# Kernel optimization log

Measured on AMD Instinct MI355X. Metric: run time of the kernel, lower is better.

The kernel has to match this reference:

```python
"""Bidirectional hybrid encoder layer: sandwich-normalised parallel-branch token mixing.

One residual layer (DEPTH=1):
  h   = RMSNorm_pre(x)
  P   = h @ W_in                      (single combined input projection, columns partitioned)
  A   = bidirectional gated DeltaNet (8 heads, centred short conv on q/k/v, per-head decay,
        chunked WY delta rule, one scan per direction with its own decay/beta, directions summed)
        -> per-head RMSNorm * SiLU(z_A) -> W_proj_A (1024 -> D_MODEL)
  B   = bidirectional GLA (4 heads, low-rank data-dependent per-key-channel decay, chunked,
        one scan per direction with its own low-rank gate, directions summed)
        -> per-head RMSNorm * SiLU(g_B) -> W_proj_B (1024 -> D_MODEL)
  m   = sigmoid(gate_A) * A + sigmoid(gate_B) * B      (per-channel input-computed gates)
  out = x + RMSNorm_post(m @ W_out)

Inputs : x (BATCH, SEQ, D_MODEL) float32, plus per-layer parameters stacked on a leading DEPTH axis.
Output : (BATCH, SEQ, D_MODEL).
"""
import math
import jax, jax.numpy as jnp
from jax import lax
import numpy as np

D_MODEL = 1024
BATCH = 8
SEQ = 2048
DEPTH = 1

GDN_HEADS = 8
GDN_HEAD_DIM = 128
GDN_WIDTH = GDN_HEADS * GDN_HEAD_DIM
CONV_K = 5
GLA_HEADS = 4
GLA_KEY_DIM = D_MODEL // 2
GLA_VAL_DIM = D_MODEL
GLA_HEAD_V = GLA_VAL_DIM // GLA_HEADS
GLA_GATE_RANK = 16
GLA_GATE_NORMALIZER = 16.0
CHUNK = 64
NORM_EPS = 1e-6

IN_SIZES = [
    3 * GDN_WIDTH,
    GDN_WIDTH,
    GDN_HEADS,
    GDN_HEADS,
    GDN_HEADS,
    GDN_HEADS,
    GLA_KEY_DIM,
    GLA_KEY_DIM,
    GLA_VAL_DIM,
    GLA_VAL_DIM,
    GLA_GATE_RANK,
    GLA_GATE_RANK,
    D_MODEL,
    D_MODEL,
]
N_IN = int(sum(IN_SIZES))
IN_SPLITS = [int(s) for s in np.cumsum(IN_SIZES)[:-1]]


def rmsnorm(x, w):
    xf = x.astype(jnp.float32)
    y = xf * lax.rsqrt(jnp.mean(xf * xf, axis=-1, keepdims=True) + NORM_EPS)
    return (y * w.astype(jnp.float32)).astype(x.dtype)


def l2norm(x):
    return x * lax.rsqrt(jnp.sum(x * x, axis=-1, keepdims=True) + NORM_EPS)


def to_heads(x, n_heads):
    b, t, _ = x.shape
    return x.reshape(b, t, n_heads, -1).transpose(0, 2, 1, 3)


def from_heads(x):
    return x.transpose(0, 2, 1, 3)


def to_chunks(x):
    b, h, t = x.shape[:3]
    return x.reshape(b, h, t // CHUNK, CHUNK, *x.shape[3:])


def centred_depthwise_conv(x, w):
    c = x.shape[-1]
    return lax.conv_general_dilated(
        x, w[:, None, :].astype(x.dtype), window_strides=(1,),
        padding=[(CONV_K // 2, CONV_K // 2)],
        dimension_numbers=("NWC", "WIO", "NWC"), feature_group_count=c)


def gated_delta_rule(q, k, v, g, beta):
    """Chunked gated delta rule over one direction.
    S_t = a_t S_{t-1} (I - b_t k_t k_t^T) + b_t v_t k_t^T,  o_t = S_t q_t.
    q,k (B,H,T,Dk) l2-normalised; v (B,H,T,Dv); g = log a_t (B,H,T); beta (B,H,T)."""
    bsz, nh, t, dk = q.shape
    dv = v.shape[-1]
    q = to_chunks(q * (dk ** -0.5))
    k = to_chunks(k)
    v = to_chunks(v)
    beta = to_chunks(beta)
    g = jnp.cumsum(to_chunks(g), axis=-1)
    incl = jnp.tril(jnp.ones((CHUNK, CHUNK), dtype=bool))
    strict = jnp.tril(jnp.ones((CHUNK, CHUNK), dtype=bool), -1)
    diff = g[..., :, None] - g[..., None, :]
    decay = jnp.where(incl, jnp.exp(jnp.where(incl, diff, 0.0)), 0.0)
    kb = k * beta[..., None]
    lower = jnp.where(strict, jnp.einsum("bhnid,bhnjd->bhnij", kb, k) * decay, 0.0)
    rhs = jnp.concatenate([v * beta[..., None], kb * jnp.exp(g)[..., None]], axis=-1)
    sol = lax.linalg.triangular_solve(lower, rhs, left_side=True, lower=True,
                                      unit_diagonal=True)
    u, w = sol[..., :dv], sol[..., dv:]
    attn = jnp.einsum("bhnid,bhnjd->bhnij", q, k) * decay
    q_dec = q * jnp.exp(g)[..., None]
    g_last = g[..., -1]
    k_dec = k * jnp.exp(g_last[..., None] - g)[..., None]

    def step(S, inp):
        u_n, w_n, attn_n, qd_n, kd_n, gl_n = inp
        v_new = u_n - jnp.einsum("bhcd,bhde->bhce", w_n, S)
        o = (jnp.einsum("bhcd,bhde->bhce", qd_n, S)
             + jnp.einsum("bhij,bhje->bhie", attn_n, v_new))
        S = S * jnp.exp(gl_n)[..., None, None] + jnp.einsum("bhcd,bhce->bhde", kd_n, v_new)
        return S, o

    xs = tuple(jnp.moveaxis(a, 2, 0) for a in (u, w, attn, q_dec, k_dec, g_last))
    S0 = jnp.zeros((bsz, nh, dk, dv), q.dtype)
    _, o = lax.scan(step, S0, xs)
    return jnp.moveaxis(o, 0, 2).reshape(bsz, nh, t, dv)


def gla_chunked(q, k, v, gk):
    """Chunked gated linear attention over one direction.
    S_t = diag(exp(gk_t)) S_{t-1} + k_t v_t^T,  o_t = S_t^T q_t.
    q,k,gk (B,H,T,Dk); v (B,H,T,Dv)."""
    bsz, nh, t, dk = q.shape
    dv = v.shape[-1]
    q = to_chunks(q * (dk ** -0.5))
    k = to_chunks(k)
    v = to_chunks(v)
    G = jnp.cumsum(to_chunks(gk), axis=3)
    qg = q * jnp.exp(G)
    kg = k * jnp.exp(-G)
    incl = jnp.tril(jnp.ones((CHUNK, CHUNK), dtype=bool))
    attn = jnp.where(incl, jnp.einsum("bhnid,bhnjd->bhnij", qg, kg), 0.0)
    intra = jnp.einsum("bhnij,bhnje->bhnie", attn, v)
    G_last = G[..., -1, :]
    k_dec = k * jnp.exp(G_last[..., None, :] - G)

    def step(S, inp):
        qg_n, kd_n, v_n, gl_n = inp
        o = jnp.einsum("bhcd,bhde->bhce", qg_n, S)
        S = S * jnp.exp(gl_n)[..., :, None] + jnp.einsum("bhcd,bhce->bhde", kd_n, v_n)
        return S, o

    xs = tuple(jnp.moveaxis(a, 2, 0) for a in (qg, k_dec, v, G_last))
    S0 = jnp.zeros((bsz, nh, dk, dv), q.dtype)
    _, inter = lax.scan(step, S0, xs)
    o = jnp.moveaxis(inter, 0, 2) + intra
    return o.reshape(bsz, nh, t, dv)


def flip_t(a):
    return jnp.flip(a, axis=2)


def hybrid_layer(x, ln_pre_w, w_in, conv_w, a_log_fwd, a_log_bwd, dt_bias_fwd, dt_bias_bwd,
                 gdn_norm_w, w_proj_gdn, gk_w2_fwd, gk_b2_fwd, gk_w2_bwd, gk_b2_bwd,
                 gla_norm_w, w_proj_gla, w_out, ln_post_w):
    f32 = jnp.float32
    h = rmsnorm(x, ln_pre_w)
    proj = h @ w_in
    (qkv_a, z_a, a_f, a_b, b_f, b_b, q_b, k_b, v_b, g_b,
     r_f, r_b, gate_a, gate_b) = jnp.split(proj, IN_SPLITS, axis=-1)

    qkv_a = jax.nn.silu(centred_depthwise_conv(qkv_a, conv_w)).astype(f32)
    q_a, k_a, v_a = jnp.split(qkv_a, 3, axis=-1)
    q_a = l2norm(to_heads(q_a, GDN_HEADS))
    k_a = l2norm(to_heads(k_a, GDN_HEADS))
    v_a = to_heads(v_a, GDN_HEADS)
    lg_f = (-jnp.exp(a_log_fwd.astype(f32)) * jax.nn.softplus(a_f.astype(f32) + dt_bias_fwd.astype(f32))).transpose(0, 2, 1)
    lg_b = (-jnp.exp(a_log_bwd.astype(f32)) * jax.nn.softplus(a_b.astype(f32) + dt_bias_bwd.astype(f32))).transpose(0, 2, 1)
    beta_f = jax.nn.sigmoid(b_f.astype(f32)).transpose(0, 2, 1)
    beta_b = jax.nn.sigmoid(b_b.astype(f32)).transpose(0, 2, 1)
    o_a = (gated_delta_rule(q_a, k_a, v_a, lg_f, beta_f)
           + flip_t(gated_delta_rule(flip_t(q_a), flip_t(k_a), flip_t(v_a),
                                     flip_t(lg_b), flip_t(beta_b))))
    o_a = rmsnorm(from_heads(o_a), gdn_norm_w)
    o_a = o_a * jax.nn.silu(z_a.astype(f32)).reshape(o_a.shape)
    y_a = o_a.reshape(x.shape[0], x.shape[1], GDN_WIDTH).astype(x.dtype) @ w_proj_gdn

    q_bh = to_heads(q_b.astype(f32), GLA_HEADS)
    k_bh = to_heads(k_b.astype(f32), GLA_HEADS)
    v_bh = to_heads(v_b.astype(f32), GLA_HEADS)
    gk_f = jax.nn.log_sigmoid((r_f @ gk_w2_fwd + gk_b2_fwd).astype(f32)) / GLA_GATE_NORMALIZER
    gk_b = jax.nn.log_sigmoid((r_b @ gk_w2_bwd + gk_b2_bwd).astype(f32)) / GLA_GATE_NORMALIZER
    gk_f = to_heads(gk_f, GLA_HEADS)
    gk_b = to_heads(gk_b, GLA_HEADS)
    o_b = (gla_chunked(q_bh, k_bh, v_bh, gk_f)
           + flip_t(gla_chunked(flip_t(q_bh), flip_t(k_bh), flip_t(v_bh), flip_t(gk_b))))
    o_b = rmsnorm(from_heads(o_b), gla_norm_w)
    o_b = o_b * jax.nn.silu(g_b.astype(f32)).reshape(o_b.shape)
    y_b = o_b.reshape(x.shape[0], x.shape[1], GLA_VAL_DIM).astype(x.dtype) @ w_proj_gla

    merged = jax.nn.sigmoid(gate_a) * y_a + jax.nn.sigmoid(gate_b) * y_b
    out = merged @ w_out
    return x + rmsnorm(out, ln_post_w)


def setup_inputs(seed: int = 0) -> dict:
    key = jax.random.key(seed)
    ks = jax.random.split(key, 20)
    L, D = DEPTH, D_MODEL

    def nrm(k, shape, scale):
        return jax.random.normal(k, shape, jnp.float32) * scale

    def dt_bias(k):
        u = jax.random.uniform(k, (L, GDN_HEADS), jnp.float32)
        dt = jnp.exp(u * (math.log(0.1) - math.log(0.001)) + math.log(0.001))
        return dt + jnp.log(-jnp.expm1(-dt))

    def a_log(k):
        return jnp.log(jax.random.uniform(k, (L, GDN_HEADS), jnp.float32, 1.0, 16.0))

    return {
        "x": nrm(ks[0], (BATCH, SEQ, D), 1.0),
        "ln_pre_w": 1.0 + nrm(ks[1], (L, D), 0.02),
        "w_in": nrm(ks[2], (L, D, N_IN), D ** -0.5),
        "conv_w": nrm(ks[3], (L, CONV_K, 3 * GDN_WIDTH), CONV_K ** -0.5),
        "a_log_fwd": a_log(ks[4]),
        "a_log_bwd": a_log(ks[5]),
        "dt_bias_fwd": dt_bias(ks[6]),
        "dt_bias_bwd": dt_bias(ks[7]),
        "gdn_norm_w": 1.0 + nrm(ks[8], (L, GDN_HEAD_DIM), 0.02),
        "w_proj_gdn": nrm(ks[9], (L, GDN_WIDTH, D), GDN_WIDTH ** -0.5),
        "gk_w2_fwd": nrm(ks[10], (L, GLA_GATE_RANK, GLA_KEY_DIM), GLA_GATE_RANK ** -0.5),
        "gk_b2_fwd": nrm(ks[11], (L, GLA_KEY_DIM), 0.01),
        "gk_w2_bwd": nrm(ks[12], (L, GLA_GATE_RANK, GLA_KEY_DIM), GLA_GATE_RANK ** -0.5),
        "gk_b2_bwd": nrm(ks[13], (L, GLA_KEY_DIM), 0.01),
        "gla_norm_w": 1.0 + nrm(ks[14], (L, GLA_HEAD_V), 0.02),
        "w_proj_gla": nrm(ks[15], (L, GLA_VAL_DIM, D), GLA_VAL_DIM ** -0.5),
        "w_out": nrm(ks[16], (L, D, D), D ** -0.5),
        "ln_post_w": 1.0 + nrm(ks[17], (L, D), 0.02),
    }


def reference(x, ln_pre_w, w_in, conv_w, a_log_fwd, a_log_bwd, dt_bias_fwd, dt_bias_bwd,
              gdn_norm_w, w_proj_gdn, gk_w2_fwd, gk_b2_fwd, gk_w2_bwd, gk_b2_bwd,
              gla_norm_w, w_proj_gla, w_out, ln_post_w):
    h = x
    for l in range(DEPTH):
        h = hybrid_layer(h, ln_pre_w[l], w_in[l], conv_w[l], a_log_fwd[l], a_log_bwd[l],
                         dt_bias_fwd[l], dt_bias_bwd[l], gdn_norm_w[l], w_proj_gdn[l],
                         gk_w2_fwd[l], gk_b2_fwd[l], gk_w2_bwd[l], gk_b2_bwd[l],
                         gla_norm_w[l], w_proj_gla[l], w_out[l], ln_post_w[l])
    return h
```

## Files before the change

### kernel.hip

```cpp
#include <hip/hip_runtime.h>
#include <cstdio>
#include <cstdint>

#define GAS __attribute__((address_space(1)))
#define LAS __attribute__((address_space(3)))
typedef unsigned short bf16;
typedef unsigned v4u __attribute__((ext_vector_type(4)));
typedef unsigned v2u __attribute__((ext_vector_type(2)));
typedef float f32x4 __attribute__((ext_vector_type(4)));
#define LDS_WAIT() asm volatile("s_waitcnt lgkmcnt(0)" ::: "memory")

constexpr int BATCH = 8, SEQ = 2048, D = 1024, M = BATCH * SEQ, NIN = 9280;
constexpr float EPS = 1e-6f;
constexpr size_t MiB = 1 << 20;
constexpr int SRC_QKVA = 0, SRC_ZA = 3072, SRC_AF = 4096, SRC_QB = 4128, SRC_KB = 4640, SRC_VB = 5152, SRC_GB = 6176, SRC_RF = 7200, SRC_GA = 7232, SRC_GBm = 8256;

__device__ __forceinline__ unsigned f2bf(float f) { unsigned u = __builtin_bit_cast(unsigned, f); return (u + 0x7fffu + ((u >> 16) & 1u)) >> 16; }
__device__ __forceinline__ unsigned pk2(float lo, float hi) { return f2bf(lo) | (f2bf(hi) << 16); }
__device__ __forceinline__ float bf2f(unsigned short b) { return __builtin_bit_cast(float, (unsigned)b << 16); }
__device__ __forceinline__ float bflo(unsigned w) { return __builtin_bit_cast(float, w << 16); }
__device__ __forceinline__ float bfhi(unsigned w) { return __builtin_bit_cast(float, w & 0xffff0000u); }
__device__ __forceinline__ float sigmoidf_(float x) { return 1.0f / (1.0f + __expf(-x)); }
__device__ __forceinline__ float siluf_(float x) { return x / (1.0f + __expf(-x)); }
__device__ __forceinline__ float wave_sum(float v) {
// ... 681 lines not shown
#pragma unroll
        for (int pp = 0; pp < 16; ++pp) {
            const LAS float* rr = (const LAS float*)(lds + L_R) + (pg * 16 + pp) * 32;
            float xf = bf_, xb = bb_;
#pragma unroll
            for (int i4 = 0; i4 < 4; ++i4) { const f32x4 a = *(const LAS f32x4*)(rr + 4 * i4), b = *(const LAS f32x4*)(rr + 16 + 4 * i4);
                xf += a.x * wf[4 * i4] + a.y * wf[4 * i4 + 1] + a.z * wf[4 * i4 + 2] + a.w * wf[4 * i4 + 3];
                xb += b.x * wb[4 * i4] + b.y * wb[4 * i4 + 1] + b.z * wb[4 * i4 + 2] + b.w * wb[4 * i4 + 3]; }
            lf[pp] = logsig2(xf) * (1.f / 16.f); lb[pp] = logsig2(xb) * (1.f / 16.f);
        }
#pragma unroll
        for (int pp = 1; pp < 16; ++pp) lf[pp] += lf[pp - 1];
#pragma unroll
        for (int pp = 14; pp >= 0; --pp) lb[pp] += lb[pp + 1];
        LAS float* tot = (LAS float*)(lds + L_TOT);
        tot[pg * 128 + dd] = lf[15]; tot[512 + pg * 128 + dd] = lb[0];
        LBAR();
        float offf = 0.f, offb = 0.f, glf = 0.f, glb = 0.f;
#pragma unroll
        for (int g = 0; g < 4; ++g) { const float tf = tot[g * 128 + dd], tb = tot[512 + g * 128 + dd]; glf += tf; glb += tb; if (g < pg) offf += tf; if (g > pg) offb += tb; }
        const float eglf = __builtin_amdgcn_exp2f(glf), eglb = __builtin_amdgcn_exp2f(glb);
        if (pg == 0) { float* sc = (float*)(blob + B_SC); sc[dd] = eglf; sc[128 + dd] = eglb; }
#pragma unroll
        for (int pp = 0; pp < 16; ++pp) {
            const int o = (pg * 16 + pp) * QS_ + dd * 2;
            const float qv = bf2f(*(const LAS unsigned short*)(lds + L_QGF + o)) * QSCALE, kv = bf2f(*(const LAS unsigned short*)(lds + L_KGF + o));
            const float ef = __builtin_amdgcn_exp2f(lf[pp] + offf), eb = __builtin_amdgcn_exp2f(lb[pp] + offb);
            const float rf = __builtin_amdgcn_rcpf(ef), rb = __builtin_amdgcn_rcpf(eb);
            *(LAS unsigned short*)(lds + L_QGF + o) = (unsigned short)(pkbf(qv * ef, 0.f) & 0xffffu);
            *(LAS unsigned short*)(lds + L_KGF + o) = (unsigned short)(pkbf(kv * rf, 0.f) & 0xffffu);
            *(LAS unsigned short*)(lds + L_KDF + o) = (unsigned short)(pkbf(kv * rf * eglf, 0.f) & 0xffffu);
            *(LAS unsigned short*)(lds + L_QGB + o) = (unsigned short)(pkbf(qv * eb, 0.f) & 0xffffu);
            *(LAS unsigned short*)(lds + L_KGB + o) = (unsigned short)(pkbf(kv * rb, 0.f) & 0xffffu);
            *(LAS unsigned short*)(lds + L_KDB + o) = (unsigned short)(pkbf(kv * rb * eglb, 0.f) & 0xffffu);
        }
    }
    LBAR();
    { const int un = unit + G; if (un < nunits) GLA_PREFETCH(un); }
    if (w < 4) {
        const int rt = w >> 1, ct = w & 1, r = lane & 31, hh = lane >> 5;
        f32x16 af = zero16(), ab = zero16();
        if (rt >= ct) { const LAS unsigned char* ia = lds + L_QGF + (32 * rt + r) * QS_ + 16 * hh; const LAS unsigned char* ib = lds + L_KGF + (32 * ct + r) * QS_ + 16 * hh;
#pragma unroll
            for (int ks = 0; ks < 8; ++ks) af = MFMA32(*(const LAS bf16x8*)(ia + 32 * ks), *(const LAS bf16x8*)(ib + 32 * ks), af); }
        if (rt <= ct) { const LAS unsigned char* ia = lds + L_QGB + (32 * rt + r) * QS_ + 16 * hh; const LAS unsigned char* ib = lds + L_KGB + (32 * ct + r) * QS_ + 16 * hh;
#pragma unroll
            for (int ks = 0; ks < 8; ++ks) ab = MFMA32(*(const LAS bf16x8*)(ia + 32 * ks), *(const LAS bf16x8*)(ib + 32 * ks), ab); }
        const int j = 32 * ct + r;
#pragma unroll
        for (int reg = 0; reg < 16; ++reg) { const int i = 32 * rt + (reg & 3) + 8 * (reg >> 2) + 4 * hh;
            const float val = (i >= j ? af[reg] : 0.f) + (i <= j ? ab[reg] : 0.f);
            *(LAS unsigned short*)(lds + L_AS + i * AS_ + j * 2) = (unsigned short)(pkbf(val, 0.f) & 0xffffu); }
    } else {
        for (int blk = w - 4; blk < 64; blk += 4) {
            const int wh = blk >> 4, b = blk & 15; v4u f; int off;
            if (wh == 0)      { f = gdn::frag_rm_perm(lds + L_QGF, QS_, b >> 3, b & 7, lane); off = B_QGF; }
            else if (wh == 1) { f = gdn::frag_rm_perm(lds + L_QGB, QS_, b >> 3, b & 7, lane); off = B_QGB; }
            else if (wh == 2) { f = frag_tr_nat(lds + L_KDF, QS_, 32 * (b >> 2), b & 3, lane); off = B_KDTF; }
            else              { f = frag_tr_nat(lds + L_KDB, QS_, 32 * (b >> 2), b & 3, lane); off = B_KDTB; }
            *(v4u*)(blob + off + b * 1024 + lane * 16) = f;
        }
    }
    LBAR();
    {
        const int ct = w, r = lane & 31, hh = lane >> 5;
        f32x16 o[2] = {zero16(), zero16()};
#pragma unroll
        for (int ks = 0; ks < 4; ++ks) {
            const v4u fb = frag_tr_nat(lds + L_V, VS_, 32 * ct, ks, lane);
            *(v4u*)(blobB + B_VB + (ct * 4 + ks) * 1024 + lane * 16) = fb;
            const bf16x8 bfr = __builtin_bit_cast(bf16x8, fb);
#pragma unroll
            for (int rt = 0; rt < 2; ++rt) o[rt] = MFMA32(*(const LAS bf16x8*)(lds + L_AS + (32 * rt + r) * AS_ + (16 * ks + 8 * hh) * 2), bfr, o[rt]);
        }
        unsigned long long* ip = (unsigned long long*)(blobB + B_INTRA) + (size_t)ct * 512 + lane;
#pragma unroll
        for (int rt = 0; rt < 2; ++rt)
#pragma unroll
            for (int g = 0; g < 4; ++g) ip[(rt * 4 + g) * 64] = (unsigned long long)pkbf(o[rt][4 * g], o[rt][4 * g + 1]) | ((unsigned long long)pkbf(o[rt][4 * g + 2], o[rt][4 * g + 3]) << 32);
    }
    LBAR();
  }
#undef GLA_PREFETCH
}

struct GlaChainArgs {
    const unsigned char* blobA;
    const unsigned char* blobB;
    unsigned char* stg;
    unsigned* flag;
    int nseq, flags;
};
namespace gla { constexpr int CB_Y = 17408, CB_BUF = 66560, CB_END = 2 * CB_BUF; }
__device__ __forceinline__ void gla_chain_unit(LAS unsigned char* lds, const GlaChainArgs& A, int item) {
    using namespace gla;
    int tid_l = threadIdx.x; asm volatile("" : "+v"(tid_l));
    const int tid = tid_l, lane = tid & 63, w = __builtin_amdgcn_readfirstlane(tid >> 6);
    const int hh = lane >> 5;
    const int c = item & 1, h = (item >> 1) & 3, sq = item >> 3; const int flags = A.flags;
    const size_t unit0 = (size_t)(sq * 4 + h) * NCH;
    f32x16 S[4];
#pragma unroll
    for (int t = 0; t < 4; ++t) S[t] = zero16();
    unsigned long long pwn[8]; bool have = false; unsigned fnext = 0u;
#define GLA_ISSUE(s_, buf_) do { if (!(flags & 4)) { const int n_ = c ? NCH - 1 - (s_) : (s_); const unsigned char* bl_ = A.blobA + (unit0 + n_) * BLOBA; const unsigned char* bb_ = A.blobB + (unit0 + n_) * BLOBB; \
        LAS unsigned char* d_ = lds + (buf_) * CB_BUF; glds_blocks(d_, bl_ + (c ? B_QGB : B_QGF), 16, w, 8, lane); if (w == 7) glds_blocks(d_ + 16384, bl_ + B_SC, 1, 0, 1, lane); \
        glds_blocks(d_ + CB_Y, bl_ + (c ? B_KDTB : B_KDTF), 16, w, 8, lane); glds_blocks(d_ + CB_Y + 16384, bb_ + B_VB, 32, w, 8, lane); } } while (0)
    GLA_ISSUE(0, 0);
    __syncthreads();
    for (int s = 0; s < NCH; ++s) {
        const int n = c ? NCH - 1 - s : s;
        unsigned long long* sp = (unsigned long long*)(A.stg + (unit0 + n) * 32768) + (size_t)w * 512 + lane;
        unsigned* fl = A.flag + (unit0 + n) * 8 + w;
        unsigned long long pw[8];
        if (s >= NCH / 2 && !(flags & 1)) {
            if (have) {
#pragma unroll
                for (int i = 0; i < 8; ++i) pw[i] = pwn[i];
            } else {
                for (unsigned sp_ = 0; __builtin_amdgcn_readfirstlane((int)__hip_atomic_load(fl, __ATOMIC_RELAXED, __HIP_MEMORY_SCOPE_AGENT)) == 0 && sp_ < CHAIN_SPIN_CAP; ++sp_) __builtin_amdgcn_s_sleep(2);
#pragma unroll
                for (int i = 0; i < 8; ++i) pw[i] = __hip_atomic_load(sp + i * 64, __ATOMIC_RELAXED, __HIP_MEMORY_SCOPE_AGENT);
            }
        }
        have = false;
        if (s + 1 >= NCH / 2 && s + 1 < NCH && !(flags & 1) && __builtin_amdgcn_readfirstlane((int)fnext) != 0) {
            const int n1 = c ? NCH - 2 - s : s + 1; const unsigned long long* sp1 = (const unsigned long long*)(A.stg + (unit0 + n1) * 32768) + (size_t)w * 512 + lane;
#pragma unroll
            for (int i = 0; i < 8; ++i) pwn[i] = __hip_atomic_load(sp1 + i * 64, __ATOMIC_RELAXED, __HIP_MEMORY_SCOPE_AGENT);
            have = true;
        }
        if (s + 2 >= NCH / 2 && s + 2 < NCH && !(flags & 1)) { const int n2 = c ? NCH - 3 - s : s + 2; fnext = __hip_atomic_load(A.flag + (unit0 + n2) * 8 + w, __ATOMIC_RELAXED, __HIP_MEMORY_SCOPE_AGENT); }
        if (s + 1 < NCH) GLA_ISSUE(s + 1, (s + 1) & 1);
        const LAS unsigned char* X = lds + (s & 1) * CB_BUF; const LAS unsigned char* Y = X + CB_Y;
        const LAS float* EG = (const LAS float*)(X + 16384) + c * 128;
        bf16x8 sb[8];
#pragma unroll
        for (int t = 0; t < 4; ++t) { sb[2 * t] = pack8(S[t], 0); sb[2 * t + 1] = pack8(S[t], 1); }
        f32x16 o[2] = {zero16(), zero16()};
        {   constexpr int R = 6; bf16x8 ring[R];
#pragma unroll
            for (int i = 0; i < R; ++i) ring[i] = lds_frag(X, i, lane);
#pragma unroll
            for (int i = 0; i < 16; ++i) { o[i >> 3] = MFMA32(ring[i % R], sb[i & 7], o[i >> 3]); if (i + R < 16) ring[i % R] = lds_frag(X, i + R, lane); __builtin_amdgcn_sched_barrier(0); }
        }
        if (!(flags & 1)) {
            if (s < NCH / 2) {
#pragma unroll
                for (int rt = 0; rt < 2; ++rt)
#pragma unroll
                    for (int g = 0; g < 4; ++g) __hip_atomic_store(sp + (rt * 4 + g) * 64, (unsigned long long)pkbf(o[rt][4 * g], o[rt][4 * g + 1]) | ((unsigned long long)pkbf(o[rt][4 * g + 2], o[rt][4 * g + 3]) << 32), __ATOMIC_RELAXED, __HIP_MEMORY_SCOPE_AGENT);
            } else {
#pragma unroll
                for (int rt = 0; rt < 2; ++rt)
#pragma unroll
                    for (int g = 0; g < 4; ++g) { const unsigned plo = (unsigned)pw[rt * 4 + g], phi = (unsigned)(pw[rt * 4 + g] >> 32);
                        __hip_atomic_store(sp + (rt * 4 + g) * 64, (unsigned long long)pkbf(o[rt][4 * g] + bflo(plo), o[rt][4 * g + 1] + bfhi(plo)) | ((unsigned long long)pkbf(o[rt][4 * g + 2] + bflo(phi), o[rt][4 * g + 3] + bfhi(phi)) << 32), __ATOMIC_RELAXED, __HIP_MEMORY_SCOPE_AGENT); }
            }
        }
        {
            bf16x8 bfr[4];
#pragma unroll
            for (int ks = 0; ks < 4; ++ks) bfr[ks] = lds_frag(Y + 16384, w * 4 + ks, lane);
#pragma unroll
            for (int t = 0; t < 4; ++t)
#pragma unroll
                for (int g = 0; g < 4; ++g) { const f32x4 ev = *(const LAS f32x4*)(EG + 32 * t + 8 * g + 4 * hh);
                    S[t][4 * g] *= ev.x; S[t][4 * g + 1] *= ev.y; S[t][4 * g + 2] *= ev.z; S[t][4 * g + 3] *= ev.w; }
            constexpr int R = 5; bf16x8 ring[R];
#pragma unroll
            for (int i = 0; i < R; ++i) ring[i] = lds_frag(Y, i, lane);
#pragma unroll
            for (int i = 0; i < 16; ++i) { S[i >> 2] = MFMA32(ring[i % R], bfr[i & 3], S[i >> 2]); if (i + R < 16) ring[i % R] = lds_frag(Y, i + R, lane); __builtin_amdgcn_sched_barrier(0); }
        }
        if (!(flags & 1)) { asm volatile("s_waitcnt vmcnt(0)" ::: "memory"); if (lane == 0) __hip_atomic_store(fl, s < NCH / 2 ? 1u : 2u, __ATOMIC_RELAXED, __HIP_MEMORY_SCOPE_AGENT); }
        __syncthreads();
    }
#undef GLA_ISSUE
}

template <int NC, bool S16>
__device__ __forceinline__ void p4_unit(LAS unsigned char* lds, const unsigned char* slot, const unsigned char* intra, const bf16* zg, const float* nw, bf16* out, const unsigned* done) {
    int tid_l = threadIdx.x; asm volatile("" : "+v"(tid_l));
    const int tid = tid_l, lane = tid & 63, w = __builtin_amdgcn_readfirstlane(tid >> 6), r = lane & 31, hh = lane >> 5;
    constexpr int ST = NC * 2 + 16, NB = (NC / 32) * 8, CPR = NC / 8;
    if (done) {
        for (unsigned sp_ = 0; sp_ < (1u << 22); ++sp_) { const unsigned f = lane < 8 ? __hip_atomic_load(done + lane, __ATOMIC_RELAXED, __HIP_MEMORY_SCOPE_AGENT) : 2u; if (__all(f == 2u)) break; __builtin_amdgcn_s_sleep(8); }
    }
    for (int b = w; b < NB; b += 8) {
        const unsigned long long v = __hip_atomic_load((const unsigned long long*)slot + b * 64 + lane, __ATOMIC_RELAXED, __HIP_MEMORY_SCOPE_AGENT);
        float x0 = bflo((unsigned)v), x1 = bfhi((unsigned)v), x2 = bflo((unsigned)(v >> 32)), x3 = bfhi((unsigned)(v >> 32));
        if (intra) { const unsigned long long iv = ((const unsigned long long*)intra)[b * 64 + lane];
            x0 += bflo((unsigned)iv); x1 += bfhi((unsigned)iv); x2 += bflo((unsigned)(iv >> 32)); x3 += bfhi((unsigned)(iv >> 32)); }
        int row, col;
        if (S16) { row = 16 * (b & 3) + 4 * (lane >> 4); col = 16 * (b >> 2) + (lane & 15); }
        else { row = 32 * ((b >> 2) & 1) + 8 * (b & 3) + 4 * hh; col = 32 * (b >> 3) + r; }
        LAS unsigned char* p = lds + row * ST + col * 2;
        const unsigned a = pkbf(x0, x1), bq = pkbf(x2, x3);
        *(LAS unsigned short*)p = (unsigned short)(a & 0xffffu); *(LAS unsigned short*)(p + ST) = (unsigned short)(a >> 16);
        *(LAS unsigned short*)(p + 2 * ST) = (unsigned short)(bq & 0xffffu); *(LAS unsigned short*)(p + 3 * ST) = (unsigned short)(bq >> 16);
    }
    __syncthreads();
#pragma unroll
    for (int it = 0; it < (64 * CPR) / 512; ++it) {
        const int idx = it * 512 + tid, row = idx / CPR, ch = idx % CPR;
        const v4u xw = *(const LAS v4u*)(lds + row * ST + ch * 16);
        float x[8] = {bflo(xw.x), bfhi(xw.x), bflo(xw.y), bfhi(xw.y), bflo(xw.z), bfhi(xw.z), bflo(xw.w), bfhi(xw.w)};
        float ss = 0.f;
#pragma unroll
        for (int i = 0; i < 8; ++i) ss += x[i] * x[i];
        ss = row16_sum(ss);
        if (NC == 256) ss += __shfl_xor(ss, 16);
        const float rstd = 1.0f / sqrtf(ss * (1.0f / NC) + EPS);
        f32x4 w0 = *(const f32x4*)(nw + ch * 8), w1 = *(const f32x4*)(nw + ch * 8 + 4);
        if (zg) { const v4u zw = *(const v4u*)(zg + (size_t)row * 1024 + ch * 8);
            const float z[8] = {bflo(zw.x), bfhi(zw.x), bflo(zw.y), bfhi(zw.y), bflo(zw.z), bfhi(zw.z), bflo(zw.w), bfhi(zw.w)};
            w0.x *= z[0] * __builtin_amdgcn_rcpf(1.0f + __expf(-z[0])); w0.y *= z[1] * __builtin_amdgcn_rcpf(1.0f + __expf(-z[1])); w0.z *= z[2] * __builtin_amdgcn_rcpf(1.0f + __expf(-z[2])); w0.w *= z[3] * __builtin_amdgcn_rcpf(1.0f + __expf(-z[3]));
            w1.x *= z[4] * __builtin_amdgcn_rcpf(1.0f + __expf(-z[4])); w1.y *= z[5] * __builtin_amdgcn_rcpf(1.0f + __expf(-z[5])); w1.z *= z[6] * __builtin_amdgcn_rcpf(1.0f + __expf(-z[6])); w1.w *= z[7] * __builtin_amdgcn_rcpf(1.0f + __expf(-z[7])); }
        v4u o; o.x = pkbf(x[0] * rstd * w0.x, x[1] * rstd * w0.y); o.y = pkbf(x[2] * rstd * w0.z, x[3] * rstd * w0.w); o.z = pkbf(x[4] * rstd * w1.x, x[5] * rstd * w1.y); o.w = pkbf(x[6] * rstd * w1.z, x[7] * rstd * w1.w);
        *(v4u*)(out + (size_t)row * 1024 + ch * 8) = o;
    }
    __syncthreads();
}
#define XB_TMO      128
#define XB_XCNT(j)  (256  + 64 * (j))
#define XB_XSUB(j)  (1280 + 64 * (j))
#define XB_XGEN(j)  (2304 + 64 * (j))
#define XB_TOP      3328
#define XB_TOPGEN   3392
#define XCD_BAR_WORDS 3456
#define XB_SPIN_CAP (1u << 18)

__device__ __forceinline__ unsigned xb_ld(unsigned* p)              { return __hip_atomic_load(p, __ATOMIC_RELAXED, __HIP_MEMORY_SCOPE_AGENT); }
__device__ __forceinline__ unsigned xb_add(unsigned* p, unsigned v) { return __hip_atomic_fetch_add(p, v, __ATOMIC_RELAXED, __HIP_MEMORY_SCOPE_AGENT); }
__device__ __forceinline__ unsigned xb_xcc_id() { return (unsigned)__builtin_amdgcn_s_getreg((3 << 11) | 20) & 0xFu; }
#define XB_SPIN(cond, bar) do { unsigned _sp = 0; while (cond) { __builtin_amdgcn_s_sleep(1); \
    if ((++_sp & 255u) == 0u) { if (xb_ld(&(bar)[XB_TMO])) break; if (_sp > XB_SPIN_CAP) { atomicAdd(&(bar)[XB_TMO], 1u); break; } } } } while (0)

struct XcdBarrier {
    unsigned* bar; unsigned x;
    volatile LAS unsigned* st;
};

__device__ __forceinline__ XcdBarrier xcd_barrier_post(unsigned* bar, volatile LAS unsigned* st) {
    XcdBarrier b; b.bar = bar; b.x = xb_xcc_id(); b.st = st;
    if (threadIdx.x == 0) (void)xb_add(&bar[XB_XCNT(b.x)], 1u);
    return b;
}
__device__ __forceinline__ void xcd_barrier_complete(unsigned* bar, unsigned x, unsigned& nloc, unsigned& nx) {
    const unsigned G = gridDim.x * gridDim.y * gridDim.z;
    unsigned sum, cnt, mine, sp = 0u;
    for (;;) {
        sum = 0u; cnt = 0u; mine = 0u;
#pragma unroll
        for (unsigned j = 0; j < 16; ++j) { const unsigned c = xb_ld(&bar[XB_XCNT(j)]); sum += c; cnt += (c > 0u) ? 1u : 0u; mine = (j == x) ? c : mine; }
        if (sum == G) break;
        __builtin_amdgcn_s_sleep(1);
        if ((++sp & 255u) == 0u) { if (xb_ld(&bar[XB_TMO])) break; if (sp > XB_SPIN_CAP) { atomicAdd(&bar[XB_TMO], 1u); break; } }
    }
    nloc = mine > 0u ? mine : 1u; nx = cnt > 0u ? cnt : 1u;
}

__device__ __forceinline__ void xcd_barrier(const XcdBarrier& b) {
    asm volatile("s_waitcnt vmcnt(0)" ::: "memory");
    __syncthreads();
    if (threadIdx.x == 0) {
        unsigned* bar = b.bar;
        __builtin_amdgcn_s_waitcnt(0);
        unsigned nloc = b.st[0], nx = b.st[1];
        if (nloc == 0u) { xcd_barrier_complete(bar, b.x, nloc, nx); b.st[0] = nloc; b.st[1] = nx; }
        const unsigned old = xb_add(&bar[XB_XSUB(b.x)], 1u);
        const unsigned gen = old / nloc;
        if (old + 1u == (gen + 1u) * nloc) {
            __builtin_amdgcn_fence(__ATOMIC_RELEASE, "agent");
            asm volatile("s_waitcnt vmcnt(0)" ::: "memory");
            const unsigned og = xb_add(&bar[XB_TOP], 1u);
            const unsigned tg = og / nx;
            if (og + 1u == (tg + 1u) * nx) xb_add(&bar[XB_TOPGEN], 1u);
            else XB_SPIN(xb_ld(&bar[XB_TOPGEN]) == tg, bar);
            __builtin_amdgcn_fence(__ATOMIC_ACQUIRE, "agent");
            xb_add(&bar[XB_XGEN(b.x)], 1u);
            asm volatile("s_waitcnt vmcnt(0)" ::: "memory");
        } else {
            XB_SPIN(xb_ld(&bar[XB_XGEN(b.x)]) == gen, bar);
            __builtin_amdgcn_fence(__ATOMIC_ACQUIRE, "agent");
            asm volatile("s_waitcnt vmcnt(0)" ::: "memory");
        }
    }
    __syncthreads();
}
__device__ __forceinline__ void transpose_item(const float* W, int ldw, int src_col0, int K, int ncols, bf16* WT, int dst_row0, LAS float* scr, int item, int lane) {
    asm volatile("" : "+v"(lane));
    const int nblk = ncols / 32, kb = item / nblk, nb = item % nblk, k0 = 64 * kb, n0 = 32 * nb;
#pragma unroll 8
    for (int i = 0; i < 32; ++i) { const int kk = 2 * i + (lane >> 5); scr[kk * 33 + (lane & 31)] = W[(size_t)(k0 + kk) * ldw + src_col0 + n0 + (lane & 31)]; }
    LDS_WAIT();
    const int c = lane & 7;
#pragma unroll
    for (int j = 0; j < 4; ++j) { const int n = (lane >> 3) + 8 * j; const LAS float* s = scr + (8 * c) * 33 + n;
        v4u o; o.x = pk2(s[0 * 33], s[1 * 33]); o.y = pk2(s[2 * 33], s[3 * 33]); o.z = pk2(s[4 * 33], s[5 * 33]); o.w = pk2(s[6 * 33], s[7 * 33]);
        *(v4u*)(WT + (size_t)(dst_row0 + n0 + n) * K + k0 + 8 * c) = o; }
    LDS_WAIT();
}
__device__ __forceinline__ void h_rows(const float* x, const float* w, bf16* h, int nrows, int gw, int ngw, int lane) {
    asm volatile("" : "+v"(lane));
    for (int m = gw; m < nrows; m += ngw) {
        const f32x4* xr = (const f32x4*)(x + (size_t)m * D) + lane; f32x4 v[4]; float s = 0.f;
#pragma unroll
        for (int j = 0; j < 4; ++j) { v[j] = xr[64 * j]; s += (v[j].x * v[j].x + v[j].y * v[j].y) + (v[j].z * v[j].z + v[j].w * v[j].w); }
        const float rstd = 1.0f / sqrtf(wave_sum(s) * (1.f / D) + EPS);
        unsigned long long* o8 = (unsigned long long*)(h + (size_t)m * D) + lane;
#pragma unroll
        for (int j = 0; j < 4; ++j) { const f32x4 ww = ((const f32x4*)w)[lane + 64 * j];
            o8[64 * j] = (unsigned long long)pkbf(v[j].x * rstd * ww.x, v[j].y * rstd * ww.y) | ((unsigned long long)pkbf(v[j].z * rstd * ww.z, v[j].w * rstd * ww.w) << 32); }
    }
}
__device__ __forceinline__ void h_rows_tiles(const float* x, const float* w, const pg8::Gemm& gt, int nrows, int gw, int ngw, int lane) {
    asm volatile("" : "+v"(lane));
    for (int m = gw; m < nrows; m += ngw) {
        const f32x4* xr = (const f32x4*)(x + (size_t)m * D) + lane; f32x4 v[4]; float s = 0.f;
#pragma unroll
        for (int j = 0; j < 4; ++j) { v[j] = xr[64 * j]; s += (v[j].x * v[j].x + v[j].y * v[j].y) + (v[j].z * v[j].z + v[j].w * v[j].w); }
        const float rstd = 1.0f / sqrtf(wave_sum(s) * (1.f / D) + EPS);
        unsigned long long* o8 = (unsigned long long*)(gt.atile(m >> 8, (size_t)256 * D * 2) + (size_t)(m & 255) * D * 2) + lane;
#pragma unroll
        for (int j = 0; j < 4; ++j) { const f32x4 ww = ((const f32x4*)w)[lane + 64 * j];
            o8[64 * j] = (unsigned long long)pkbf(v[j].x * rstd * ww.x, v[j].y * rstd * ww.y) | ((unsigned long long)pkbf(v[j].z * rstd * ww.z, v[j].w * rstd * ww.w) << 32); }
    }
}
__device__ __forceinline__ void final_rows(const float* x, const float* pre, const float* w, float* out, int nrows, int gw, int ngw, int lane) {
    asm volatile("" : "+v"(lane));
    for (int m = gw; m < nrows; m += ngw) {
        const f32x4* pr = (const f32x4*)(pre + (size_t)m * D) + lane; const f32x4* xr = (const f32x4*)(x + (size_t)m * D) + lane; f32x4 v[4]; float s = 0.f;
#pragma unroll
        for (int j = 0; j < 4; ++j) { v[j] = pr[64 * j]; s += (v[j].x * v[j].x + v[j].y * v[j].y) + (v[j].z * v[j].z + v[j].w * v[j].w); }
        const float rstd = 1.0f / sqrtf(wave_sum(s) * (1.f / D) + EPS);
        f32x4* orow = (f32x4*)(out + (size_t)m * D) + lane;
#pragma unroll
        for (int j = 0; j < 4; ++j) { const f32x4 ww = ((const f32x4*)w)[lane + 64 * j]; const f32x4 xv = xr[64 * j]; orow[64 * j] = xv + v[j] * rstd * ww; }
    }
}
__device__ __forceinline__ void small_unit(LAS unsigned char* lds, const bf16* h, const bf16* wsm, float* out, int unit) {
    int tid_l = threadIdx.x; asm volatile("" : "+v"(tid_l));
    const int tid = tid_l, lane = tid & 63, w = __builtin_amdgcn_readfirstlane(tid >> 6), r = lane & 31, hh = lane >> 5;
    const int rt = (w >> 1) & 1, ct = w & 1, kh = w >> 2;
    const bf16* ap = h + (size_t)(unit * 64 + 32 * rt + r) * D + kh * 512 + 8 * hh;
    const bf16* bp = wsm + (size_t)(32 * ct + r) * D + kh * 512 + 8 * hh;
    f32x16 acc = zero16();
#pragma unroll 8
    for (int ks = 0; ks < 32; ++ks) acc = MFMA32(*(const bf16x8*)(ap + 16 * ks), *(const bf16x8*)(bp + 16 * ks), acc);
    LAS float* red = (LAS float*)lds + (w & 3) * 1024 + lane;
    if (kh == 1) {
#pragma unroll
        for (int i = 0; i < 16; ++i) red[i * 64] = acc[i]; }
    __syncthreads();
    if (kh == 0) {
        float* op = out + (size_t)(unit * 64 + 32 * rt + 4 * hh) * 64 + 32 * ct + r;
#pragma unroll
        for (int i = 0; i < 16; ++i) op[((i & 3) + 8 * (i >> 2)) * 64] = acc[i] + red[i * 64]; }
    __syncthreads();
}

constexpr int NG = 2, MG = M / NG, NSEQG = BATCH / NG;
constexpr size_t KiB = 1024;
constexpr size_t WS_CTL = 0  , WS_WTIN = 320 * KiB, WS_WTA = WS_WTIN + 18560 * KiB, WS_WTB = WS_WTA + 2 * MiB, WS_WTO = WS_WTB + 2 * MiB, WS_SMALL = WS_WTO + 2 * MiB  ,
    WS_Z = WS_SMALL + 2 * MiB  , WS_PG = WS_Z + 16 * MiB  , WS_GBLOB = WS_PG + 80 * MiB  , WS_LBLOBB = WS_GBLOB + 98 * MiB  , WS_END = WS_LBLOBB + 32 * MiB;
static_assert(WS_END <= 256 * MiB, "workspace");
constexpr size_t WS_GATES = WS_GBLOB  , WS_M1 = WS_GATES + 64 * MiB  , WS_MERGED = WS_M1 + 32 * MiB  , WS_PRE = WS_MERGED + 32 * MiB  ;
static_assert(WS_PRE + 1 * MiB <= WS_END, "overlays");
constexpr size_t HT_TILE = 256 * 1024 * 2, WS_H0 = WS_WTIN, WS_H1 = WS_PG + (size_t)NSEQG * 4 * NCH * gla::BLOBA, WS_H2 = WS_SMALL, WS_H3 = WS_END;
constexpr int HT1 = 24, HT2 = 55, HT3 = 59;
static_assert(((size_t)NSEQG * 4 * NCH * gla::BLOBA) % HT_TILE == 0 && WS_H1 + (HT2 - HT1) * HT_TILE <= WS_PG + 3 * ((size_t)MG * 2048) && HT1 * HT_TILE <= (size_t)6144 * 2048 && (HT3 - HT2) * HT_TILE <= 2 * MiB && WS_H3 + (64 - HT3) * HT_TILE <= 256 * MiB, "h tiles");
constexpr size_t PGMAT = (size_t)MG * 1024 * 2;
static_assert((size_t)NSEQG * 4 * NCH * gla::BLOBA <= 3 * PGMAT && (size_t)NSEQG * 4 * NCH * 32768 <= PGMAT && (size_t)NSEQG * 8 * NCH * 16384 <= PGMAT, "overlays");
static_assert((size_t)NSEQG * 8 * NCH * gdn::BLOB <= 98 * MiB && (size_t)NSEQG * 4 * NCH * gla::BLOBB <= 32 * MiB, "blobs");
constexpr int LDS_BYTES = 160 * 1024, LDS_BAR = LDS_BYTES - 16;
static_assert(gla::L_END <= LDS_BAR && gdn::L_END <= LDS_BAR && gdn::C_END <= LDS_BAR && gla::CB_END <= LDS_BAR && pg8::STAGE_BYTES <= LDS_BAR, "LDS");
constexpr int N_PHASES = 12;

struct MegaArgs { const float* in[18]; float* out; unsigned char* ws; int ph_lo, ph_hi; };

__global__ void __launch_bounds__(512, 2) mega(MegaArgs a) {
    extern __shared__ __attribute__((aligned(16))) unsigned char lds_raw[];
    LAS unsigned char* lds = (LAS unsigned char*)lds_raw;
    const int tid = threadIdx.x, lane = tid & 63, wave = __builtin_amdgcn_readfirstlane(tid >> 6);
    const int G = gridDim.x, bid = blockIdx.x, gw = bid * 8 + wave, ngw = G * 8;
    unsigned char* ws = a.ws;
    const float* x = a.in[0]; const float* ln_pre_w = a.in[1]; const float* w_in = a.in[2]; const float* conv_w = a.in[3];
    if (tid < 4) ((LAS unsigned*)(lds + LDS_BAR))[tid] = 0u;
    __syncthreads();
    XcdBarrier bar = xcd_barrier_post((unsigned*)(ws + WS_CTL), (volatile LAS unsigned*)(lds + LDS_BAR));
    const int lo = a.ph_lo, hi = a.ph_hi;
#define IN(k) (lo <= (k) && (k) < hi)
#define SEAM(k) do { if (IN(k) && IN((k) + 1)) xcd_barrier(bar); } while (0)
#ifndef PROBE_REPEAT
#define PROBE_REPEAT 0
#endif
#ifndef PROBE_FLAGS
#define PROBE_FLAGS 0
#endif
#define PH(k) if (IN(k)) for (int rep_ = 0; rep_ <= ((PROBE_REPEAT >> (k)) & 1); ++rep_)
#define REPBAR() do { if (rep_) xcd_barrier(bar); } while (0)
    bf16* WT_IN = (bf16*)(ws + WS_WTIN); bf16* WT_A = (bf16*)(ws + WS_WTA); bf16* WT_B = (bf16*)(ws + WS_WTB); bf16* WT_O = (bf16*)(ws + WS_WTO);
    bf16* PG = (bf16*)(ws + WS_PG); float* SMALL = (float*)(ws + WS_SMALL);
    bf16* ORAWA = (bf16*)a.out; bf16* ORAWB = (bf16*)a.out + (size_t)M * 1024;
    pg8::Gemm gh{(const bf16*)(ws + WS_H0), WT_IN + (size_t)6144 * D, M, 3072, D, 0, (const bf16*)(ws + WS_H1), (const bf16*)(ws + WS_H2), (const bf16*)(ws + WS_H3), HT1, HT2, HT3};

    PH(0) { REPBAR();
        LAS float* scr = (LAS float*)lds + wave * (64 * 33);
        constexpr int NSEG = 8;
        const int sdst[NSEG] = {0, 1024, 4096, 5120, 6144, 7168, 9216, 9248}, ssrc[NSEG] = {SRC_ZA, SRC_QKVA, SRC_QB, SRC_VB, SRC_GB, SRC_GA, SRC_AF, SRC_RF}, sn[NSEG] = {1024, 3072, 1024, 1024, 1024, 2048, 32, 32};
#pragma unroll
        for (int sgi = 0; sgi < NSEG; ++sgi) { const int nit = 16 * (sn[sgi] / 32);
            for (int it = gw; it < nit; it += ngw) transpose_item(w_in, NIN, ssrc[sgi], D, sn[sgi], WT_IN, sdst[sgi], scr, it, lane); }
        for (int it = gw; it < 512; it += ngw) transpose_item(a.in[9], D, 0, D, D, WT_A, 0, scr, it, lane);
        for (int it = gw; it < 512; it += ngw) transpose_item(a.in[15], D, 0, D, D, WT_B, 0, scr, it, lane);
        for (int it = gw; it < 512; it += ngw) transpose_item(a.in[16], D, 0, D, D, WT_O, 0, scr, it, lane);
        h_rows(x, ln_pre_w, ORAWB + (size_t)MG * 1024, MG, gw, ngw, lane);
    }
    SEAM(0);
#ifdef PROBE_BARRIERS
    for (int i = 0; i < PROBE_BARRIERS; ++i) xcd_barrier(bar);
#endif
    for (int g = 0; g < NG; ++g) {
        const int pb = 1 + 4 * g;
        const size_t r0 = (size_t)g * MG;
        const bf16* hsrc = (g == 0 ? ORAWB : ORAWA) + (size_t)MG * 1024;
        PH(pb) { REPBAR();
            for (int u = bid; u < MG / 64; u += G) small_unit(lds, hsrc, WT_IN + (size_t)9216 * D, SMALL, u);
            pg8::Gemm gm{hsrc, WT_IN, MG, 6144, D, 0}; pg8::StaticOrder S; S.init(MG, 6144, G, bid);
            pg8::EpiBf16 E{(bf16*)(ws + WS_Z), 1024, 1024, (size_t)MG * 1024};
            pg8::gemm_phase<pg8::EpiBf16, pg8::StaticOrder, true, true>(lds, gm, S, E);
        }
        SEAM(pb);
        PH(pb + 1) { REPBAR();
            GdnPrepArgs pa{PG, PG + (size_t)MG * 1024, PG + (size_t)2 * MG * 1024, SMALL, conv_w, a.in[4], a.in[5], a.in[6], a.in[7], ws + WS_GBLOB, NSEQG, rep_ ? PROBE_FLAGS : 0};
            gdn_prep_phase(lds, pa, bid, G, ws + WS_CTL + 300 * KiB);
        }
        SEAM(pb + 1);
        PH(pb + 2) { REPBAR();
            GlaPrepArgs pa{PG + (size_t)3 * MG * 1024, PG + (size_t)4 * MG * 1024, SMALL, a.in[10], a.in[11], a.in[12], a.in[13], ws + WS_PG, ws + WS_LBLOBB, NSEQG, 0};
            gla_prep_phase(lds, pa, bid, G);
        }
        SEAM(pb + 2);
        PH(pb + 3) { REPBAR();
            constexpr int NGI = NSEQG * 8 * 2, NLI = NSEQG * 4 * 2;
            unsigned* gflag = (unsigned*)(ws + WS_CTL + 32 * KiB) + (size_t)g * (NSEQG * 8 * NCH * 8); unsigned* lflag = (unsigned*)(ws + WS_CTL + 96 * KiB) + (size_t)g * (NSEQG * 4 * NCH * 8);
            if (rep_) { gflag += 32 * 1024; lflag += 32 * 1024; }
            if (bid < NGI) { if (!(rep_ && (PROBE_FLAGS & 16))) { GdnChainArgs ca{ws + WS_GBLOB, ws + WS_PG + 4 * PGMAT, gflag, NSEQG, rep_ ? PROBE_FLAGS : 0}; gdn_chain_unit(lds, ca, bid); } }
            else if (bid < NGI + NLI) { if (!(rep_ && (PROBE_FLAGS & 32))) { GlaChainArgs ca{ws + WS_PG, ws + WS_LBLOBB, ws + WS_PG + 3 * PGMAT, lflag, NSEQG, rep_ ? PROBE_FLAGS : 0}; gla_chain_unit(lds, ca, bid - NGI); } }
            else if (!rep_) {
                const int wk = bid - NGI - NLI, nwk = G - NGI - NLI;
                if (g == 0) h_rows(x + (size_t)MG * D, ln_pre_w, ORAWA + (size_t)MG * 1024, MG, wk * 8 + wave, nwk * 8, lane);
                if (g == NG - 1) h_rows_tiles(x, ln_pre_w, gh, M, wk * 8 + wave, nwk * 8, lane);
                constexpr int NPG = NSEQG * 8, NPL = NSEQG * 4;
                for (int j = wk; j < NCH * (NPG + NPL); j += nwk) {
                    const int rk = j / (NPG + NPL), idx = j % (NPG + NPL), n = (rk & 1) ? (NCH / 2 - 1 - (rk >> 1)) : (NCH / 2 + (rk >> 1));
                    if (idx < NPG) { const int u = idx * NCH + n, hd = idx % 8, sq = idx / 8;
                        p4_unit<128, true>(lds, ws + WS_PG + 4 * PGMAT + (size_t)u * 16384, nullptr, (const bf16*)(ws + WS_Z) + ((size_t)sq * SEQ + n * CHUNK) * 1024 + hd * 128, a.in[8], ORAWA + (r0 + (size_t)sq * SEQ + n * CHUNK) * 1024 + hd * 128, gflag + (size_t)u * 8); }
                    else { const int pi = idx - NPG, u = pi * NCH + n, hd = pi % 4, sq = pi / 4;
                        p4_unit<256, false>(lds, ws + WS_PG + 3 * PGMAT + (size_t)u * 32768, ws + WS_LBLOBB + (size_t)u * gla::BLOBB + gla::B_INTRA, nullptr, a.in[14], ORAWB + (r0 + (size_t)sq * SEQ + n * CHUNK) * 1024 + hd * 256, lflag + (size_t)u * 8); }
                }
            }
        }
        SEAM(pb + 3);
    }
    PH(9) { REPBAR();
        const pg8::Gemm& gm = gh; pg8::StaticOrder S; S.init(M, 3072, G, bid);
        if (rep_ == 0) { pg8::EpiP1b E{ORAWB, (bf16*)(ws + WS_GATES), (size_t)M * 1024, ORAWB};
            pg8::gemm_phase<pg8::EpiP1b, pg8::StaticOrder, true, true>(lds, gm, S, E); }
        else { pg8::EpiP1b E{ORAWB, (bf16*)(ws + WS_GATES), (size_t)M * 1024, (bf16*)(ws + WS_MERGED)};
            pg8::gemm_phase<pg8::EpiP1b, pg8::StaticOrder, true, true>(lds, gm, S, E); }
    }
    SEAM(9);
    PH(10) { REPBAR();
        pg8::Gemm gm{ORAWA, WT_A, 2 * M, 2 * D, D, 0}; pg8::PairOrder S; S.init(M, D, G, bid);
        pg8::EpiMerge E{(bf16*)(ws + WS_M1), (bf16*)(ws + WS_MERGED), (const bf16*)(ws + WS_GATES), (size_t)M * 1024, M / 256, D / 256};
        pg8::gemm_phase<pg8::EpiMerge, pg8::PairOrder, true, true>(lds, gm, S, E);
    }
    SEAM(10);
    if (IN(11)) {
        pg8::Gemm gm{(const bf16*)(ws + WS_MERGED), WT_O, M, D, D, 0}; pg8::StaticOrder S; S.init(M, D, G, bid);
        pg8::EpiRmsRes E{x, a.in[17], a.out, (float*)(ws + WS_PRE), (unsigned*)(ws + WS_CTL + 304 * KiB)};
        pg8::gemm_phase<pg8::EpiRmsRes, pg8::StaticOrder, false, true>(lds, gm, S, E);
    }
#undef IN
#undef SEAM
}

#ifndef MK_N_LAUNCHES
#define MK_N_LAUNCHES 1
#endif
extern "C" void kernel_launch(void* const* d_in, const int* in_sizes, int n_in, void* d_out, int out_size, void* d_ws, size_t ws_size, hipStream_t stream) {
    static int ready = 0;
    if (!ready) {
        if (n_in != 18 || ws_size < 256 * MiB || out_size != M * D) { fprintf(stderr, "kernel_launch: unexpected problem shape / workspace (%d inputs, ws %zu)\n", n_in, ws_size); ready = -1; return; }
        if (hipFuncSetAttribute((const void*)mega, hipFuncAttributeMaxDynamicSharedMemorySize, LDS_BYTES) != hipSuccess) { fprintf(stderr, "kernel_launch: hipFuncSetAttribute failed\n"); ready = -1; return; }
        ready = 1;
    }
    if (ready < 0) return;
    (void)hipMemsetAsync((char*)d_ws + WS_CTL, 0, 320 * 1024, stream);
    MegaArgs a{};
    for (int i = 0; i < 18; ++i) a.in[i] = (const float*)d_in[i];
    a.out = (float*)d_out; a.ws = (unsigned char*)d_ws;
#if MK_N_LAUNCHES == 1
    a.ph_lo = 0; a.ph_hi = N_PHASES;
    hipLaunchKernelGGL(mega, dim3(256), dim3(512), LDS_BYTES, stream, a);
#else
    for (int p = 0; p < N_PHASES; ++p) { a.ph_lo = p; a.ph_hi = p + 1; hipLaunchKernelGGL(mega, dim3(256), dim3(512), LDS_BYTES, stream, a); }
#endif
}
```

Before: 1.053 ms.

## Defer weight transposes to chain phase and dynamically schedule output units

```diff
diff --git a/kernel.hip b/kernel.hip
--- a/kernel.hip
+++ b/kernel.hip
@@ -1007,6 +1007,23 @@
         *(v4u*)(WT + (size_t)(dst_row0 + n0 + n) * K + k0 + 8 * c) = o; }
     LDS_WAIT();
 }
+
+constexpr int WCV_MIX = 16 * ((1024 + 3072 + 1024 + 1024 + 32 + 32) / 32), WCV_ALL = WCV_MIX + 16 * ((1024 + 2048) / 32) + 3 * 512;
+__device__ __forceinline__ void wconv_item(int it, const float* w_in, const float* wa, const float* wb, const float* wo, bf16* WT_IN, bf16* WT_A, bf16* WT_B, bf16* WT_O, LAS float* scr, int lane) {
+    constexpr int c0 = 512, c1 = c0 + 1536, c2 = c1 + 512, c3 = c2 + 512, c4 = c3 + 16, c5 = c4 + 16, c6 = c5 + 512, c7 = c6 + 1024, c8 = c7 + 512, c9 = c8 + 512;
+    static_assert(c5 == WCV_MIX && c9 + 512 == WCV_ALL, "weight conversion item list");
+    if (it < c0) transpose_item(w_in, NIN, SRC_ZA, D, 1024, WT_IN, 0, scr, it, lane);
+    else if (it < c1) transpose_item(w_in, NIN, SRC_QKVA, D, 3072, WT_IN, 1024, scr, it - c0, lane);
+    else if (it < c2) transpose_item(w_in, NIN, SRC_QB, D, 1024, WT_IN, 4096, scr, it - c1, lane);
+    else if (it < c3) transpose_item(w_in, NIN, SRC_VB, D, 1024, WT_IN, 5120, scr, it - c2, lane);
+    else if (it < c4) transpose_item(w_in, NIN, SRC_AF, D, 32, WT_IN, 9216, scr, it - c3, lane);
+    else if (it < c5) transpose_item(w_in, NIN, SRC_RF, D, 32, WT_IN, 9248, scr, it - c4, lane);
+    else if (it < c6) transpose_item(w_in, NIN, SRC_GB, D, 1024, WT_IN, 6144, scr, it - c5, lane);
+    else if (it < c7) transpose_item(w_in, NIN, SRC_GA, D, 2048, WT_IN, 7168, scr, it - c6, lane);
+    else if (it < c8) transpose_item(wa, D, 0, D, D, WT_A, 0, scr, it - c7, lane);
+    else if (it < c9) transpose_item(wb, D, 0, D, D, WT_B, 0, scr, it - c8, lane);
+    else transpose_item(wo, D, 0, D, D, WT_O, 0, scr, it - c9, lane);
+}
 __device__ __forceinline__ void h_rows(const float* x, const float* w, bf16* h, int nrows, int gw, int ngw, int lane) {
     asm volatile("" : "+v"(lane));
     for (int m = gw; m < nrows; m += ngw) {
@@ -1113,14 +1130,7 @@
 
     PH(0) { REPBAR();
         LAS float* scr = (LAS float*)lds + wave * (64 * 33);
-        constexpr int NSEG = 8;
-        const int sdst[NSEG] = {0, 1024, 4096, 5120, 6144, 7168, 9216, 9248}, ssrc[NSEG] = {SRC_ZA, SRC_QKVA, SRC_QB, SRC_VB, SRC_GB, SRC_GA, SRC_AF, SRC_RF}, sn[NSEG] = {1024, 3072, 1024, 1024, 1024, 2048, 32, 32};
-#pragma unroll
-        for (int sgi = 0; sgi < NSEG; ++sgi) { const int nit = 16 * (sn[sgi] / 32);
-            for (int it = gw; it < nit; it += ngw) transpose_item(w_in, NIN, ssrc[sgi], D, sn[sgi], WT_IN, sdst[sgi], scr, it, lane); }
-        for (int it = gw; it < 512; it += ngw) transpose_item(a.in[9], D, 0, D, D, WT_A, 0, scr, it, lane);
-        for (int it = gw; it < 512; it += ngw) transpose_item(a.in[15], D, 0, D, D, WT_B, 0, scr, it, lane);
-        for (int it = gw; it < 512; it += ngw) transpose_item(a.in[16], D, 0, D, D, WT_O, 0, scr, it, lane);
+        for (int it = gw; it < WCV_MIX; it += ngw) wconv_item(it, w_in, a.in[9], a.in[15], a.in[16], WT_IN, WT_A, WT_B, WT_O, scr, lane);
         h_rows(x, ln_pre_w, ORAWB + (size_t)MG * 1024, MG, gw, ngw, lane);
     }
     SEAM(0);
@@ -1157,9 +1167,20 @@
             else if (!rep_) {
                 const int wk = bid - NGI - NLI, nwk = G - NGI - NLI;
                 if (g == 0) h_rows(x + (size_t)MG * D, ln_pre_w, ORAWA + (size_t)MG * 1024, MG, wk * 8 + wave, nwk * 8, lane);
+                if (g == 0) { LAS float* scr = (LAS float*)lds + wave * (64 * 33);
+                    for (int it = WCV_MIX + wk * 8 + wave; it < WCV_ALL; it += nwk * 8) wconv_item(it, w_in, a.in[9], a.in[15], a.in[16], WT_IN, WT_A, WT_B, WT_O, scr, lane);
+                    __syncthreads(); }
                 if (g == NG - 1) h_rows_tiles(x, ln_pre_w, gh, M, wk * 8 + wave, nwk * 8, lane);
+            }
+            if (!rep_) {
                 constexpr int NPG = NSEQG * 8, NPL = NSEQG * 4;
-                for (int j = wk; j < NCH * (NPG + NPL); j += nwk) {
+                unsigned* qhead = (unsigned*)(ws + WS_CTL + 301 * KiB) + 64 * g;
+                for (;;) {
+                    if (tid == 0) ((LAS unsigned*)(lds + LDS_BAR))[3] = __hip_atomic_fetch_add(qhead, 1u, __ATOMIC_RELAXED, __HIP_MEMORY_SCOPE_AGENT);
+                    __syncthreads();
+                    const int j = (int)((LAS unsigned*)(lds + LDS_BAR))[3];
+                    __syncthreads();
+                    if (j >= NCH * (NPG + NPL)) break;
                     const int rk = j / (NPG + NPL), idx = j % (NPG + NPL), n = (rk & 1) ? (NCH / 2 - 1 - (rk >> 1)) : (NCH / 2 + (rk >> 1));
                     if (idx < NPG) { const int u = idx * NCH + n, hd = idx % 8, sq = idx / 8;
                         p4_unit<128, true>(lds, ws + WS_PG + 4 * PGMAT + (size_t)u * 16384, nullptr, (const bf16*)(ws + WS_Z) + ((size_t)sq * SEQ + n * CHUNK) * 1024 + hd * 128, a.in[8], ORAWA + (r0 + (size_t)sq * SEQ + n * CHUNK) * 1024 + hd * 128, gflag + (size_t)u * 8); }
```

Measured after the change: 1.022 ms. 3.0% less time.
